# Optimization experiments

Hardware: AMD Instinct MI355X
Metric: run time of the kernel (lower is better)

Reference implementation:

```python
"""One layer of a hybrid autoregressive decoder trunk (parallel gated branches).

Inputs:
  x : (BATCH, SEQ, D_MODEL) residual stream
  p : (DEPTH, BATCH, SEQ, PLE_DIM) per-layer input embeddings
  plus per-layer weights stacked along a leading DEPTH axis.
Output: (BATCH, SEQ, D_MODEL).

Per layer:
  h = RMSNorm(x)
  [q k v | B C u | gate_attn gate_conv] = h @ W_in        (one combined projection)
  y_attn = W_attn_out( StickBreakingAttn(q, k, v) )       (8 heads x 64, strictly causal)
  y_conv = W_conv_out( B * causal_dwconv3( C * u ) )      (512 channels, 8 groups)
  m = sigmoid(gate_attn) * y_attn + sigmoid(gate_conv) * y_conv
  x = x + RMSNorm(m @ W_o)
  x = x + RMSNorm( relu(RMSNorm(x) @ W_up)^2 @ W_down )
  x = x + sigmoid(RMSNorm(x) @ W_pg) * (p[i] @ W_pp)
"""
import jax, jax.numpy as jnp
from jax import lax
import numpy as np

D_MODEL = 1024
BATCH = 4
SEQ = 8192
DEPTH = 1

N_ATTN_HEADS = 8
HEAD_DIM = 64
ATTN_WIDTH = N_ATTN_HEADS * HEAD_DIM
CONV_WIDTH = 512
CONV_K = 3
D_FF = 4 * D_MODEL
PLE_DIM = 256
Q_BLOCK = 128
EPS = 1e-6
SPLIT_SIZES = (ATTN_WIDTH, ATTN_WIDTH, ATTN_WIDTH, CONV_WIDTH, CONV_WIDTH, CONV_WIDTH, D_MODEL, D_MODEL)
SPLIT_POINTS = tuple(int(v) for v in np.cumsum(SPLIT_SIZES)[:-1])
D_IN = sum(SPLIT_SIZES)


def rms_norm(x, g):
    xf = x.astype(jnp.float32)
    var = jnp.mean(xf * xf, axis=-1, keepdims=True)
    return (xf * lax.rsqrt(var + EPS) * g.astype(jnp.float32)).astype(x.dtype)


def stick_breaking_attention(q, k, v):
    b, h, s, dh = q.shape
    nblk = s // Q_BLOCK
    scale = dh ** -0.5
    kf = k.astype(jnp.float32)
    vf = v.astype(jnp.float32)
    q_blocks = q.reshape(b, h, nblk, Q_BLOCK, dh).transpose(2, 0, 1, 3, 4)
    key_pos = jnp.arange(s, dtype=jnp.int32)
    starts = jnp.arange(nblk, dtype=jnp.int32) * Q_BLOCK

    def block(args):
        qb, start = args
        z = jnp.einsum('bhqd,bhkd->bhqk', qb.astype(jnp.float32), kf) * scale
        q_pos = start + jnp.arange(Q_BLOCK, dtype=jnp.int32)
        causal = key_pos[None, :] < q_pos[:, None]
        log_beta = jax.nn.log_sigmoid(z)
        log_keep = jnp.where(causal, log_beta - z, 0.0)
        between = lax.cumsum(log_keep, axis=3, reverse=True) - log_keep
        w = jnp.where(causal, jnp.exp(log_beta + between), 0.0)
        return jnp.einsum('bhqk,bhkd->bhqd', w, vf)

    out = lax.map(block, (q_blocks, starts))
    return out.transpose(1, 2, 0, 3, 4).reshape(b, h, s, dh).astype(q.dtype)


def causal_depthwise_conv(u, w):
    c = u.shape[-1]
    return lax.conv_general_dilated(
        u, w[:, None, :].astype(u.dtype), window_strides=(1,),
        padding=((CONV_K - 1, 0),), dimension_numbers=('NWC', 'WIO', 'NWC'),
        feature_group_count=c)


def setup_inputs(seed: int = 0) -> dict:
    key = jax.random.key(seed)
    ks = jax.random.split(key, 20)
    f32 = jnp.float32

    def nrm(k, shape, fan_in):
        return jax.random.normal(k, shape, f32) * (fan_in ** -0.5)

    def gain(k, shape):
        return jnp.ones(shape, f32) + 0.05 * jax.random.normal(k, shape, f32)

    return {
        'x': jax.random.normal(ks[0], (BATCH, SEQ, D_MODEL), f32),
        'p': jax.random.normal(ks[1], (DEPTH, BATCH, SEQ, PLE_DIM), f32),
        'g_pre_mix': gain(ks[2], (DEPTH, D_MODEL)),
        'w_in': nrm(ks[3], (DEPTH, D_MODEL, D_IN), D_MODEL),
        'b_gate': 0.1 * jax.random.normal(ks[4], (DEPTH, 2 * D_MODEL), f32),
        'w_conv': nrm(ks[5], (DEPTH, CONV_K, CONV_WIDTH), CONV_K),
        'w_attn_out': nrm(ks[6], (DEPTH, ATTN_WIDTH, D_MODEL), ATTN_WIDTH),
        'w_conv_out': nrm(ks[7], (DEPTH, CONV_WIDTH, D_MODEL), CONV_WIDTH),
        'w_o': nrm(ks[8], (DEPTH, D_MODEL, D_MODEL), D_MODEL),
        'g_post_mix': gain(ks[9], (DEPTH, D_MODEL)),
        'g_pre_mlp': gain(ks[10], (DEPTH, D_MODEL)),
        'w_up': nrm(ks[11], (DEPTH, D_MODEL, D_FF), D_MODEL),
        'w_down': nrm(ks[12], (DEPTH, D_FF, D_MODEL), D_FF),
        'g_post_mlp': gain(ks[13], (DEPTH, D_MODEL)),
        'g_ple': gain(ks[14], (DEPTH, D_MODEL)),
        'w_ple_gate': nrm(ks[15], (DEPTH, D_MODEL, D_MODEL), D_MODEL),
        'w_ple_proj': nrm(ks[16], (DEPTH, PLE_DIM, D_MODEL), PLE_DIM),
    }


def reference(x, p, g_pre_mix, w_in, b_gate, w_conv, w_attn_out, w_conv_out, w_o,
              g_post_mix, g_pre_mlp, w_up, w_down, g_post_mlp, g_ple, w_ple_gate, w_ple_proj):
    bsz, seq, _ = x.shape
    for i in range(DEPTH):
        h = rms_norm(x, g_pre_mix[i])
        proj = h @ w_in[i]
        q, k, v, cb, cc, cu, ga, gc = jnp.split(proj, SPLIT_POINTS, axis=-1)

        def heads(t):
            return t.reshape(bsz, seq, N_ATTN_HEADS, HEAD_DIM).transpose(0, 2, 1, 3)

        o = stick_breaking_attention(heads(q), heads(k), heads(v))
        o = o.transpose(0, 2, 1, 3).reshape(bsz, seq, ATTN_WIDTH)
        y_attn = o @ w_attn_out[i]

        y_conv = (cb * causal_depthwise_conv(cc * cu, w_conv[i])) @ w_conv_out[i]

        gates = jax.nn.sigmoid(jnp.concatenate([ga, gc], axis=-1) + b_gate[i])
        gate_attn, gate_conv = jnp.split(gates, 2, axis=-1)
        mixed = (gate_attn * y_attn + gate_conv * y_conv) @ w_o[i]
        x = x + rms_norm(mixed, g_post_mix[i])

        h = rms_norm(x, g_pre_mlp[i])
        f = jnp.square(jax.nn.relu(h @ w_up[i])) @ w_down[i]
        x = x + rms_norm(f, g_post_mlp[i])

        ple_gate = jax.nn.sigmoid(rms_norm(x, g_ple[i]) @ w_ple_gate[i])
        x = x + ple_gate * (p[i] @ w_ple_proj[i])
    return x
```

## Files before the change

kernel.hip:

```cpp
#include <hip/hip_runtime.h>
#include <hip/hip_cooperative_groups.h>
#include <cstdio>
#include <cstdint>
namespace cg = cooperative_groups;
namespace pg8 {
#define PG8_LAS __attribute__((address_space(3)))
typedef unsigned short bf16_t;
typedef short bf16x8 __attribute__((ext_vector_type(8)));
typedef float f32x4 __attribute__((ext_vector_type(4)));
typedef unsigned u32x4 __attribute__((ext_vector_type(4)));
constexpr int BM = 256, BK = 64, HALF = 128, HTB = HALF * BK * 2  , STAGE_BYTES = 8 * HTB, NXCD = 8, WGM = 8;

__host__ __device__ __forceinline__ int lds_byte(int r, int c) { const int st = (r >> 4) * 2 + (c >> 5), rr = r & 15, cc = c & 31, ob = rr * 64 + cc * 2; return st * 1024 + (ob ^ (((ob >> 9) & 1) << 5)); }
__host__ __device__ __forceinline__ void stage_rc(int b, int& R, int& C) { const int st = b / 1024, sb = b % 1024, swz = sb ^ (((sb >> 9) & 1) << 5); R = (st >> 1) * 16 + swz / 64; C = (st & 1) * 32 + (swz % 64) / 2; }
__host__ __device__ __forceinline__ int perm32(int rho) { const int n = rho >> 4, i = rho & 15; return 8 * (i >> 2) + 4 * n + (i & 3); }

struct Unit { int pm, pn; };
struct Gemm { const bf16_t* A; const bf16_t* Bt; int M, N, K; };

struct StaticOrder {
    int nM, nN, nwg, G, c;
    __host__ __device__ void init(int M, int N, int G_, int c_) { nM = M / BM; nN = N / BM; nwg = nM * nN; G = G_; c = c_; }
    __host__ __device__ bool next(int i, Unit& u) const {
        const long L = (long)i * G + c; if (L >= nwg) return false;
        int wgid = (int)L; { const int q = nwg / NXCD, r = nwg % NXCD, xcd = wgid % NXCD, off = wgid / NXCD; wgid = (xcd < r ? xcd * (q + 1) : r * (q + 1) + (xcd - r) * q) + off; }
        const int nig = WGM * nN, gid = wgid / nig, fm = gid * WGM, gsz = (nM - fm) < WGM ? (nM - fm) : WGM;
        u.pm = fm + ((wgid % nig) % gsz); u.pn = (wgid % nig) / gsz; return true;
    }
    __device__ __forceinline__ void a_ready(const Unit&) const {}
    __device__ __forceinline__ void done(const Unit&) const {}
};

__device__ __forceinline__ unsigned cvt_pk_bf16(float lo, float hi) { unsigned r; asm volatile("v_cvt_pk_bf16_f32 %0, %1, %2" : "=v"(r) : "v"(lo), "v"(hi)); return r; }
typedef float f32x2 __attribute__((ext_vector_type(2)));
typedef __bf16 bf16x2_t __attribute__((ext_vector_type(2)));
__device__ __forceinline__ unsigned pk_bf16(float lo, float hi) { f32x2 v = {lo, hi}; bf16x2_t b = __builtin_convertvector(v, bf16x2_t); return __builtin_bit_cast(unsigned, b); }
__device__ __forceinline__ float bf_lo(unsigned w) { return __uint_as_float(w << 16); }
__device__ __forceinline__ float bf_hi(unsigned w) { return __uint_as_float(w & 0xffff0000u); }
__device__ __forceinline__ float sigmoidf_fast(float x) { return __builtin_amdgcn_rcpf(1.0f + __builtin_amdgcn_exp2f(-1.4426950408889634f * x)); }
__device__ __forceinline__ u32x4 pack8(const f32x4 a, const f32x4 b) { u32x4 w; w.x = pk_bf16(a[0], a[1]); w.y = pk_bf16(a[2], a[3]); w.z = pk_bf16(b[0], b[1]); w.w = pk_bf16(b[2], b[3]); return w; }
__device__ __forceinline__ void unpack8(const u32x4 w, f32x4& a, f32x4& b) { a = (f32x4){bf_lo(w.x), bf_hi(w.x), bf_lo(w.y), bf_hi(w.y)}; b = (f32x4){bf_lo(w.z), bf_hi(w.z), bf_lo(w.w), bf_hi(w.w)}; }

template <class F> struct EpiTile8 {
    static constexpr bool PERM = true, AFTER_DRAIN = false;
    F f;
    __device__ __forceinline__ void operator()(const f32x4 (&acc)[2][2][4][2], const Unit& u, int wr, int wc, int fr, int fq) const {
        const int row0 = u.pm * BM + wr * 64 + fr, col0 = u.pn * BM + wc * 32 + 8 * fq;
#pragma unroll
        for (int ai = 0; ai < 2; ++ai)
#pragma unroll
            for (int m = 0; m < 4; ++m)
#pragma unroll
                for (int bj = 0; bj < 2; ++bj) f(row0 + ai * HALF + m * 16, col0 + bj * HALF, u.pn, acc[ai][bj][m][0], acc[ai][bj][m][1]);
    }
};
struct FProj { bf16_t* O; const float* bgate;
    __device__ __forceinline__ void operator()(int row, int col, int pn, f32x4 v0, f32x4 v1) const {
        if (pn >= 12) { const f32x4 b0 = *(const f32x4*)(bgate + col - 3072), b1 = *(const f32x4*)(bgate + col - 3072 + 4);
#pragma unroll
            for (int i = 0; i < 4; ++i) { v0[i] = sigmoidf_fast(v0[i] + b0[i]); v1[i] = sigmoidf_fast(v1[i] + b1[i]); } }
        *(u32x4*)(O + (size_t)row * 5120 + col) = pack8(v0, v1); } };
struct FMixA { bf16_t* MB; const bf16_t* G;
    __device__ __forceinline__ void operator()(int row, int col, int, f32x4 v0, f32x4 v1) const {
        f32x4 g0, g1; unpack8(*(const u32x4*)(G + (size_t)row * 5120 + col), g0, g1);
        *(u32x4*)(MB + (size_t)row * 1024 + col) = pack8(v0 * g0, v1 * g1); } };
struct FMixC { bf16_t* MB; const bf16_t* G;
    __device__ __forceinline__ void operator()(int row, int col, int, f32x4 v0, f32x4 v1) const {
        f32x4 g0, g1, m0, m1; unpack8(*(const u32x4*)(G + (size_t)row * 5120 + col), g0, g1); unpack8(*(const u32x4*)(MB + (size_t)row * 1024 + col), m0, m1);
        *(u32x4*)(MB + (size_t)row * 1024 + col) = pack8(m0 + v0 * g0, m1 + v1 * g1); } };
template <int ACT  > struct FStore { bf16_t* O; int ldc;
    __device__ __forceinline__ void operator()(int row, int col, int, f32x4 v0, f32x4 v1) const {
        if (ACT == 1) {
#pragma unroll
            for (int i = 0; i < 4; ++i) { const float a = fmaxf(v0[i], 0.f), b = fmaxf(v1[i], 0.f); v0[i] = a * a; v1[i] = b * b; } }
        if (ACT == 2) {
#pragma unroll
            for (int i = 0; i < 4; ++i) { v0[i] = sigmoidf_fast(v0[i]); v1[i] = sigmoidf_fast(v1[i]); } }
        *(u32x4*)(O + (size_t)row * ldc + col) = pack8(v0, v1); } };
struct FFinal { float* out; const bf16_t* GB;
    __device__ __forceinline__ void operator()(int row, int col, int, f32x4 v0, f32x4 v1) const {
        f32x4 g0, g1; unpack8(*(const u32x4*)(GB + (size_t)row * 1024 + col), g0, g1);
        float* p = out + (size_t)row * 1024 + col; const f32x4 x0 = *(const f32x4*)p, x1 = *(const f32x4*)(p + 4);
        *(f32x4*)p = x0 + g0 * v0; *(f32x4*)(p + 4) = x1 + g1 * v1; } };

template <class Epi, class Sched, bool ALIGN_EPI = false, bool SP2 = false>
__device__ __forceinline__ void gemm_phase(PG8_LAS unsigned char* lds, const Gemm g, const Sched& S, const Epi& E) {
    const int tid = threadIdx.x, wid = __builtin_amdgcn_readfirstlane(tid >> 6), lane = tid & 63, wr = wid >> 2, wc = wid & 3, fr = lane & 15, fq = lane >> 4;
    const int K = g.K, nt = K / BK;
    unsigned voffA[2], voffB[2];
#pragma unroll
    for (int i = 0; i < 2; ++i) { int R, C; stage_rc(tid * 16 + i * 8192, R, C); const int Rb = Epi::PERM ? ((R & ~31) + perm32(R & 31)) : R;
        voffA[i] = (unsigned)(R * K + C) * 2u; voffB[i] = (unsigned)(Rb * K + C) * 2u; }
    const size_t kstep = (size_t)(BK * 2);
    const size_t hstep = (size_t)HALF * K * 2;
    const size_t tstep = 2 * hstep;
    const unsigned ldsw = (unsigned)wid * 1024u;
    const int aoff = lds_byte(wr * 64 + fr, fq * 8), boff = lds_byte(wc * 32 + fr, fq * 8);
#define PG8_SA(b, h) (((b) * 2 + (h)) * HTB)
#define PG8_SB(b, h) ((4 + (b) * 2 + (h)) * HTB)
#define PG8_STAGE(bufoff, gbase, voff) do { _Pragma("unroll") for (int _i = 0; _i < 2; ++_i) \
        __builtin_amdgcn_global_load_lds((const unsigned*)((const char*)(gbase) + (voff)[_i]), (PG8_LAS unsigned*)(lds + (bufoff) + ldsw + _i * 8192), 16, 0, 0); } while (0)
#define PG8_LDA(dst, b, h) do { _Pragma("unroll") for (int m = 0; m < 4; ++m) _Pragma("unroll") for (int k = 0; k < 2; ++k) dst[m][k] = *(const PG8_LAS bf16x8*)(lds + PG8_SA(b, h) + aoff + m * 2048 + k * 1024); } while (0)
#define PG8_LDB(dst, b, h) do { _Pragma("unroll") for (int n = 0; n < 2; ++n) _Pragma("unroll") for (int k = 0; k < 2; ++k) dst[n][k] = *(const PG8_LAS bf16x8*)(lds + PG8_SB(b, h) + boff + n * 2048 + k * 1024); } while (0)
#define PG8_MMA(ai, bj, At, Bt) do { __builtin_amdgcn_s_setprio(1); _Pragma("unroll") for (int m = 0; m < 4; ++m) _Pragma("unroll") for (int n = 0; n < 2; ++n) _Pragma("unroll") for (int k = 0; k < 2; ++k) \
        acc[ai][bj][m][n] = __builtin_amdgcn_mfma_f32_16x16x32_bf16(Bt[n][k], At[m][k], acc[ai][bj][m][n], 0, 0, 0); __builtin_amdgcn_s_setprio(0); } while (0)
#define PG8_WAIT_V(n) asm volatile("s_waitcnt vmcnt(" #n ")" ::: "memory")
#define PG8_WAIT_L(n) asm volatile("s_waitcnt lgkmcnt(" #n ")" ::: "memory")
#define PG8_BAR __builtin_amdgcn_s_barrier()
#define PG8_SCHED __builtin_amdgcn_sched_barrier(0)
    Unit cur, nxt; int ui = 0;
    if (!S.next(0, cur)) return;
    f32x4 acc[2][2][4][2];
#pragma unroll
    for (int a = 0; a < 2; ++a)
#pragma unroll
        for (int b = 0; b < 2; ++b)
#pragma unroll
            for (int m = 0; m < 4; ++m)
#pragma unroll
                for (int n = 0; n < 2; ++n) acc[a][b][m][n] = (f32x4){0.f, 0.f, 0.f, 0.f};
    bf16x8 At[4][2], B0[2][2], B1[2][2];
    const char* cA = (const char*)g.A + (size_t)cur.pm * tstep; const char* cB = (const char*)g.Bt + (size_t)cur.pn * tstep;
    S.a_ready(cur);
    if constexpr (SP2) {
        PG8_STAGE(PG8_SB(0, 0), cB, voffB); PG8_STAGE(PG8_SB(0, 1), cB + hstep, voffB); PG8_STAGE(PG8_SA(0, 0), cA, voffA); PG8_STAGE(PG8_SA(0, 1), cA + hstep, voffA);
        if (wr == 1) PG8_BAR;
        PG8_WAIT_V(2); PG8_BAR;
        PG8_STAGE(PG8_SB(1, 0), cB + kstep, voffB); PG8_STAGE(PG8_SA(1, 0), cA + kstep, voffA); PG8_STAGE(PG8_SB(1, 1), cB + hstep + kstep, voffB);
        PG8_WAIT_V(6); PG8_BAR;
    } else {
        PG8_STAGE(PG8_SB(0, 0), cB, voffB); PG8_STAGE(PG8_SA(0, 0), cA, voffA); PG8_STAGE(PG8_SB(0, 1), cB + hstep, voffB); PG8_STAGE(PG8_SA(0, 1), cA + hstep, voffA);
        if (wr == 1) PG8_BAR;
        PG8_WAIT_V(4); PG8_BAR;
        PG8_STAGE(PG8_SB(1, 0), cB + kstep, voffB); PG8_STAGE(PG8_SA(1, 0), cA + kstep, voffA); PG8_STAGE(PG8_SB(1, 1), cB + hstep + kstep, voffB);
        PG8_WAIT_V(6); PG8_BAR;
    }
    for (;;) {
        const bool has_next = S.next(ui + 1, nxt);
        const char* nA = has_next ? (const char*)g.A + (size_t)nxt.pm * tstep : cA; const char* nB = has_next ? (const char*)g.Bt + (size_t)nxt.pn * tstep : cB;
        for (int t = 0; t < nt; t += 2) {
            const bool last = (t == nt - 2);
            const char* a1 = cA + (size_t)(t + 1) * kstep;
            const char* a2 = last ? nA : cA + (size_t)(t + 2) * kstep; const char* b2 = last ? nB : cB + (size_t)(t + 2) * kstep;
            const char* a3 = a2 + kstep; const char* b3 = b2 + kstep;
            if (last && has_next) S.a_ready(nxt);
            if constexpr (SP2) {
            PG8_LDB(B0, 0, 0); PG8_LDB(B1, 0, 1); PG8_SCHED; PG8_LDA(At, 0, 0); PG8_STAGE(PG8_SA(1, 1), a1 + hstep, voffA);
            PG8_WAIT_V(8); PG8_WAIT_L(0); PG8_BAR; PG8_MMA(0, 0, At, B0); PG8_MMA(0, 1, At, B1); PG8_BAR; PG8_SCHED;
            PG8_LDA(At, 0, 1); PG8_STAGE(PG8_SB(0, 0), b2, voffB); PG8_STAGE(PG8_SB(0, 1), b2 + hstep, voffB); PG8_STAGE(PG8_SA(0, 0), a2, voffA);
            PG8_WAIT_V(8); PG8_WAIT_L(0); PG8_BAR; PG8_MMA(1, 0, At, B0); PG8_MMA(1, 1, At, B1); PG8_BAR; PG8_SCHED;
            PG8_LDB(B0, 1, 0); PG8_LDB(B1, 1, 1); PG8_SCHED; PG8_LDA(At, 1, 0); PG8_STAGE(PG8_SA(0, 1), a2 + hstep, voffA);
            PG8_WAIT_V(8); PG8_WAIT_L(0); PG8_BAR; PG8_MMA(0, 0, At, B0); PG8_MMA(0, 1, At, B1); PG8_BAR; PG8_SCHED;
            PG8_LDA(At, 1, 1); PG8_STAGE(PG8_SB(1, 0), b3, voffB); PG8_STAGE(PG8_SB(1, 1), b3 + hstep, voffB); PG8_STAGE(PG8_SA(1, 0), a3, voffA);
            PG8_WAIT_V(8); PG8_WAIT_L(0); PG8_BAR; PG8_MMA(1, 0, At, B0); PG8_MMA(1, 1, At, B1); PG8_BAR; PG8_SCHED;
            } else {
            PG8_LDB(B0, 0, 0); PG8_SCHED; PG8_LDA(At, 0, 0); PG8_STAGE(PG8_SA(1, 1), a1 + hstep, voffA);
            PG8_WAIT_L(8); PG8_BAR; PG8_WAIT_L(0); PG8_MMA(0, 0, At, B0); PG8_BAR; PG8_SCHED;
            PG8_LDB(B1, 0, 1); PG8_STAGE(PG8_SB(0, 0), b2, voffB);
            PG8_BAR; PG8_WAIT_L(0); PG8_MMA(0, 1, At, B1); PG8_BAR;
            PG8_LDA(At, 0, 1); PG8_STAGE(PG8_SA(0, 0), a2, voffA);
            PG8_BAR; PG8_WAIT_L(0); PG8_MMA(1, 0, At, B0); PG8_BAR; PG8_SCHED;
            PG8_STAGE(PG8_SB(0, 1), b2 + hstep, voffB);
            PG8_WAIT_V(6); PG8_BAR; PG8_MMA(1, 1, At, B1); PG8_BAR;
            PG8_LDB(B0, 1, 0); PG8_SCHED; PG8_LDA(At, 1, 0); PG8_STAGE(PG8_SA(0, 1), a2 + hstep, voffA);
            PG8_WAIT_L(8); PG8_BAR; PG8_WAIT_L(0); PG8_MMA(0, 0, At, B0); PG8_BAR; PG8_SCHED;
            PG8_LDB(B1, 1, 1); PG8_STAGE(PG8_SB(1, 0), b3, voffB);
            PG8_BAR; PG8_WAIT_L(0); PG8_MMA(0, 1, At, B1); PG8_BAR;
            PG8_LDA(At, 1, 1); PG8_STAGE(PG8_SA(1, 0), a3, voffA);
            PG8_BAR; PG8_WAIT_L(0); PG8_MMA(1, 0, At, B0); PG8_BAR; PG8_SCHED;
            PG8_STAGE(PG8_SB(1, 1), b3 + hstep, voffB);
            PG8_WAIT_V(6); PG8_BAR; PG8_MMA(1, 1, At, B1); PG8_BAR;
            }
        }
        if constexpr (ALIGN_EPI) { if (wr == 0) PG8_BAR; }
        if constexpr (!Epi::AFTER_DRAIN) { E(acc, cur, wr, wc, fr, fq); S.done(cur); }
        if (!has_next) break;
#pragma unroll
        for (int a = 0; a < 2; ++a)
#pragma unroll
            for (int b = 0; b < 2; ++b)
#pragma unroll
                for (int m = 0; m < 4; ++m)
#pragma unroll
                    for (int n = 0; n < 2; ++n) acc[a][b][m][n] = (f32x4){0.f, 0.f, 0.f, 0.f};
        cur = nxt; cA = nA; cB = nB; ++ui;
        if constexpr (ALIGN_EPI) { if (wr == 1) PG8_BAR; }
    }
    PG8_WAIT_V(0);
    if constexpr (!ALIGN_EPI) { if (wr == 0) PG8_BAR; }
    PG8_BAR;
    if constexpr (Epi::AFTER_DRAIN) { E.fused(acc, cur, wr, wc, fr, fq, lds, wid, lane); S.done(cur); }
#undef PG8_SA
#undef PG8_SB
#undef PG8_STAGE
#undef PG8_LDA
#undef PG8_LDB
#undef PG8_MMA
#undef PG8_WAIT_V
#undef PG8_WAIT_L
#undef PG8_BAR
#undef PG8_SCHED
}
}

constexpr int NWAVES = 8;
constexpr int BATCH = 4, SEQ = 8192, D = 1024, M = BATCH * SEQ, DIN = 5120, FF = 4096, PLE = 256, AW = 512, NH = 8, HD = 64;
constexpr float EPS = 1e-6f;
constexpr int C_Q = 0, C_K = 512, C_V = 1024, C_CB = 1536, C_CC = 2048, C_CU = 2560, C_GA = 3072, C_GC = 4096;
constexpr size_t MiB = 1u << 20;
constexpr size_t WS_WIN = 1 * MiB, WS_WA = 11 * MiB, WS_WC = 12 * MiB, WS_WO = 13 * MiB, WS_WUP = 15 * MiB, WS_WDN = 23 * MiB, WS_WPG = 31 * MiB, WS_WPP = 33 * MiB;
constexpr size_t WS_R1 = 34 * MiB;
constexpr size_t WS_R2 = 98 * MiB;
constexpr size_t WS_R3 = 162 * MiB;
constexpr size_t WS_PB = 482 * MiB;
constexpr size_t WS_END = 498 * MiB;
constexpr int RING_BYTES = 131072, LDS_BYTES = 147456;

#define GAS __attribute__((address_space(1)))
#define LAS __attribute__((address_space(3)))
typedef unsigned short bf16;
typedef unsigned v4u __attribute__((ext_vector_type(4)));
typedef unsigned v2u __attribute__((ext_vector_type(2)));
typedef float f32x4 __attribute__((ext_vector_type(4)));
typedef float f32x16 __attribute__((ext_vector_type(16)));
typedef short bf16x8 __attribute__((ext_vector_type(8)));
using pg8::pk_bf16; using pg8::bf_lo; using pg8::bf_hi;
#define LDS_WAIT() asm volatile("s_waitcnt lgkmcnt(0)" ::: "memory")

__device__ __forceinline__ float wave_sum(float v) {
#pragma unroll
    for (int o = 1; o < 64; o <<= 1) v += __shfl_xor(v, o);
    return v;
}
__device__ __forceinline__ void p0_transpose_item(const float* W, int K, int N, bf16* WT, LAS float* scr, int item, int lane) {
    const int nblk = N / 32, kb = item / nblk, nb = item % nblk, k0 = 64 * kb, n0 = 32 * nb;
#pragma unroll 8
    for (int i = 0; i < 32; ++i) { const int kk = 2 * i + (lane >> 5); scr[kk * 33 + (lane & 31)] = W[(size_t)(k0 + kk) * N + n0 + (lane & 31)]; }
    LDS_WAIT(); asm volatile("" ::: "memory");
    const int c = lane & 7;
#pragma unroll
    for (int j = 0; j < 4; ++j) { const int n = (lane >> 3) + 8 * j; const LAS float* s = scr + (8 * c) * 33 + n;
        v4u o; o.x = pk_bf16(s[0 * 33], s[1 * 33]); o.y = pk_bf16(s[2 * 33], s[3 * 33]); o.z = pk_bf16(s[4 * 33], s[5 * 33]); o.w = pk_bf16(s[6 * 33], s[7 * 33]);
        *(v4u*)(WT + (size_t)(n0 + n) * K + k0 + 8 * c) = o; }
    LDS_WAIT(); asm volatile("" ::: "memory");
}
__device__ __forceinline__ void rms_row_to_bf16(const float* xrow, const float* g, bf16* orow, int lane) {
    const f32x4* xr = (const f32x4*)xrow + lane; const f32x4* gr = (const f32x4*)g + lane;
    f32x4 v[4]; float s = 0.f;
#pragma unroll
    for (int j = 0; j < 4; ++j) { v[j] = xr[64 * j]; s += (v[j].x * v[j].x + v[j].y * v[j].y) + (v[j].z * v[j].z + v[j].w * v[j].w); }
    const float rstd = 1.0f / sqrtf(wave_sum(s) * (1.f / D) + EPS);
    v2u* o8 = (v2u*)orow + lane;
#pragma unroll
    for (int j = 0; j < 4; ++j) { const f32x4 gg = gr[64 * j]; v2u w; w.x = pk_bf16(v[j].x * rstd * gg.x, v[j].y * rstd * gg.y); w.y = pk_bf16(v[j].z * rstd * gg.z, v[j].w * rstd * gg.w); o8[64 * j] = w; }
}
__device__ __forceinline__ void res_norm_row(const bf16* yrow, const float* base, float* out, const float* g1, const float* g2, bf16* xn, int lane) {
    const v2u* yr = (const v2u*)yrow + lane; const f32x4* br = (const f32x4*)base + lane; const f32x4* g1r = (const f32x4*)g1 + lane; const f32x4* g2r = (const f32x4*)g2 + lane;
    f32x4 y[4], x[4]; float s = 0.f;
#pragma unroll
    for (int j = 0; j < 4; ++j) { const v2u w = yr[64 * j]; y[j] = (f32x4){bf_lo(w.x), bf_hi(w.x), bf_lo(w.y), bf_hi(w.y)}; x[j] = br[64 * j];
        s += (y[j].x * y[j].x + y[j].y * y[j].y) + (y[j].z * y[j].z + y[j].w * y[j].w); }
    const float rstd = 1.0f / sqrtf(wave_sum(s) * (1.f / D) + EPS);
    float s2 = 0.f;
#pragma unroll
    for (int j = 0; j < 4; ++j) { const f32x4 gg = g1r[64 * j]; x[j] = x[j] + y[j] * rstd * gg; s2 += (x[j].x * x[j].x + x[j].y * x[j].y) + (x[j].z * x[j].z + x[j].w * x[j].w); }
    f32x4* orow = (f32x4*)out + lane;
#pragma unroll
    for (int j = 0; j < 4; ++j) orow[64 * j] = x[j];
    const float rstd2 = 1.0f / sqrtf(wave_sum(s2) * (1.f / D) + EPS);
    v2u* o8 = (v2u*)xn + lane;
#pragma unroll
    for (int j = 0; j < 4; ++j) { const f32x4 gg = g2r[64 * j]; v2u w; w.x = pk_bf16(x[j].x * rstd2 * gg.x, x[j].y * rstd2 * gg.y); w.y = pk_bf16(x[j].z * rstd2 * gg.z, x[j].w * rstd2 * gg.w); o8[64 * j] = w; }
}

#define MFMA32(a, b, c) __builtin_amdgcn_mfma_f32_32x32x16_bf16((a), (b), (c), 0, 0, 0)
__device__ __forceinline__ void attn_unit(const bf16* __restrict__ PROJ, bf16* __restrict__ O, int b, int h, int qt, int lane) {
    const int r = lane & 31, hh = lane >> 5;
    const size_t rowbase = (size_t)b * SEQ;
    const int t0 = qt * 32;
    const bf16* qp = PROJ + (rowbase + t0 + r) * DIN + C_Q + h * HD + 8 * hh;
    bf16x8 qf[4];
#pragma unroll
    for (int ds = 0; ds < 4; ++ds) qf[ds] = *(const bf16x8*)(qp + 16 * ds);
    f32x16 o0, o1;
#pragma unroll
    for (int i = 0; i < 16; ++i) { o0[i] = 0.f; o1[i] = 0.f; }
    float A = 0.f;
    const float L2E = 1.4426950408889634f, LN2 = 0.6931471805599453f;
    for (int kb = qt; kb >= 0; --kb) {
        const int k0 = kb * 32;
        const bf16* kp = PROJ + (rowbase + k0 + r) * DIN + C_K + h * HD + 8 * hh;
        bf16x8 kf[4];
#pragma unroll
        for (int ds = 0; ds < 4; ++ds) kf[ds] = *(const bf16x8*)(kp + 16 * ds);
        const bf16* vp = PROJ + (rowbase + k0 + 4 * hh) * DIN + C_V + h * HD + r;
        bf16x8 va[2][2];
#pragma unroll
        for (int s = 0; s < 2; ++s)
#pragma unroll
            for (int dh = 0; dh < 2; ++dh)
#pragma unroll
                for (int j = 0; j < 8; ++j) va[s][dh][j] = (short)vp[(size_t)(16 * s + 8 * (j >> 2) + (j & 3)) * DIN + 32 * dh];
        f32x16 st;
#pragma unroll
        for (int i = 0; i < 16; ++i) st[i] = 0.f;
#pragma unroll
        for (int ds = 0; ds < 4; ++ds) st = MFMA32(kf[ds], qf[ds], st);
        const bool diag = (kb == qt);
        float lk[16], lb[16];
#pragma unroll
        for (int i = 0; i < 16; ++i) {
            const float z = st[i] * 0.125f;
            const float e = __builtin_amdgcn_exp2f(-fabsf(z) * L2E);
            const float l = __builtin_amdgcn_logf(1.0f + e) * LN2;
            lb[i] = fminf(z, 0.f) - l;
            lk[i] = -fmaxf(z, 0.f) - l;
            if (diag) { const int kk = (i & 3) + 8 * (i >> 2) + 4 * hh; if (!(kk < r)) { lk[i] = 0.f; lb[i] = -INFINITY; } }
        }
        float within[16], c[4], cp[4];
#pragma unroll
        for (int g = 0; g < 4; ++g) { const float s3 = lk[4 * g + 3], s2 = s3 + lk[4 * g + 2], s1 = s2 + lk[4 * g + 1]; c[g] = s1 + lk[4 * g];
            within[4 * g + 3] = 0.f; within[4 * g + 2] = s3; within[4 * g + 1] = s2; within[4 * g] = s1; }
#pragma unroll
        for (int g = 0; g < 4; ++g) cp[g] = __shfl_xor(c[g], 32);
        const float T0 = c[0] + cp[0], T1 = c[1] + cp[1], T2 = c[2] + cp[2], T3 = c[3] + cp[3];
        float suf[4]; suf[3] = 0.f; suf[2] = T3; suf[1] = T3 + T2; suf[0] = suf[1] + T1;
        const float total = suf[0] + T0;
        float w[16];
#pragma unroll
        for (int g = 0; g < 4; ++g) { const float base = A + suf[g] + (hh == 0 ? cp[g] : 0.f);
#pragma unroll
            for (int i = 0; i < 4; ++i) w[4 * g + i] = __builtin_amdgcn_exp2f((lb[4 * g + i] + (base + within[4 * g + i])) * L2E); }
        v4u p0, p1;
        p0.x = pk_bf16(w[0], w[1]); p0.y = pk_bf16(w[2], w[3]); p0.z = pk_bf16(w[4], w[5]); p0.w = pk_bf16(w[6], w[7]);
        p1.x = pk_bf16(w[8], w[9]); p1.y = pk_bf16(w[10], w[11]); p1.z = pk_bf16(w[12], w[13]); p1.w = pk_bf16(w[14], w[15]);
        const bf16x8 x0 = __builtin_bit_cast(bf16x8, p0), x1 = __builtin_bit_cast(bf16x8, p1);
        o0 = MFMA32(va[0][0], x0, o0); o0 = MFMA32(va[1][0], x1, o0);
        o1 = MFMA32(va[0][1], x0, o1); o1 = MFMA32(va[1][1], x1, o1);
        A += total;
        if (__builtin_amdgcn_ballot_w64(A > -88.0f) == 0ull) break;
    }
    bf16* op = O + (rowbase + t0 + r) * AW + h * HD + 4 * hh;
#pragma unroll
    for (int g = 0; g < 4; ++g) {
        v2u a; a.x = pk_bf16(o0[4 * g], o0[4 * g + 1]); a.y = pk_bf16(o0[4 * g + 2], o0[4 * g + 3]); *(v2u*)(op + 8 * g) = a;
        v2u c2; c2.x = pk_bf16(o1[4 * g], o1[4 * g + 1]); c2.y = pk_bf16(o1[4 * g + 2], o1[4 * g + 3]); *(v2u*)(op + 32 + 8 * g) = c2;
    }
}
__device__ __forceinline__ void conv_item(const bf16* __restrict__ PROJ, const float* __restrict__ wconv, bf16* __restrict__ CM, int it) {
    const int cgp = it & 63, run = it >> 6, c0 = cgp * 8; const int t_start = run * 16; const bool first = (t_start % SEQ) == 0;
    f32x4 w0a = *(const f32x4*)(wconv + c0), w0b = *(const f32x4*)(wconv + c0 + 4), w1a = *(const f32x4*)(wconv + AW + c0), w1b = *(const f32x4*)(wconv + AW + c0 + 4),
          w2a = *(const f32x4*)(wconv + 2 * AW + c0), w2b = *(const f32x4*)(wconv + 2 * AW + c0 + 4);
    f32x4 m2a = {0.f, 0.f, 0.f, 0.f}, m2b = m2a, m1a = m2a, m1b = m2a;
    if (!first) {
        f32x4 a0, a1, b0, b1;
        pg8::unpack8(*(const v4u*)(PROJ + (size_t)(t_start - 2) * DIN + C_CC + c0), a0, a1); pg8::unpack8(*(const v4u*)(PROJ + (size_t)(t_start - 2) * DIN + C_CU + c0), b0, b1); m2a = a0 * b0; m2b = a1 * b1;
        pg8::unpack8(*(const v4u*)(PROJ + (size_t)(t_start - 1) * DIN + C_CC + c0), a0, a1); pg8::unpack8(*(const v4u*)(PROJ + (size_t)(t_start - 1) * DIN + C_CU + c0), b0, b1); m1a = a0 * b0; m1b = a1 * b1;
    }
#pragma unroll 4
    for (int t = 0; t < 16; ++t) {
        const bf16* rowp = PROJ + (size_t)(t_start + t) * DIN + c0;
        f32x4 a0, a1, b0, b1, g0, g1;
        pg8::unpack8(*(const v4u*)(rowp + C_CC), a0, a1); pg8::unpack8(*(const v4u*)(rowp + C_CU), b0, b1); pg8::unpack8(*(const v4u*)(rowp + C_CB), g0, g1);
        const f32x4 ma = a0 * b0, mb = a1 * b1;
        const f32x4 ra = g0 * (w0a * m2a + w1a * m1a + w2a * ma), rb = g1 * (w0b * m2b + w1b * m1b + w2b * mb);
        *(v4u*)(CM + (size_t)(t_start + t) * AW + c0) = pg8::pack8(ra, rb);
        m2a = m1a; m2b = m1b; m1a = ma; m1b = mb;
    }
}

struct Args { const float* in[17]; float* out; unsigned char* ws; int ph_lo, ph_hi; };
__global__ void __launch_bounds__(NWAVES * 64, 2) fwd_megakernel(Args args) {
    extern __shared__ __attribute__((aligned(16))) unsigned char lds_raw[];
    LAS unsigned char* lds = (LAS unsigned char*)lds_raw;
    cg::grid_group grid = cg::this_grid();
    const int tid = threadIdx.x, lane = tid & 63, wave = __builtin_amdgcn_readfirstlane(tid >> 6);
    const int G = gridDim.x, bx = blockIdx.x;
    const int gw = bx * NWAVES + wave, NGW = G * NWAVES;
    unsigned char* ws = args.ws;
    const float* x = args.in[0]; const float* p = args.in[1]; const float* g_pre_mix = args.in[2]; const float* w_in = args.in[3]; const float* b_gate = args.in[4];
    const float* w_conv = args.in[5]; const float* w_attn_out = args.in[6]; const float* w_conv_out = args.in[7]; const float* w_o = args.in[8]; const float* g_post_mix = args.in[9];
    const float* g_pre_mlp = args.in[10]; const float* w_up = args.in[11]; const float* w_down = args.in[12]; const float* g_post_mlp = args.in[13]; const float* g_ple = args.in[14];
    const float* w_ple_gate = args.in[15]; const float* w_ple_proj = args.in[16];
    float* out = args.out;
    bf16* Win_t = (bf16*)(ws + WS_WIN); bf16* Wa_t = (bf16*)(ws + WS_WA); bf16* Wc_t = (bf16*)(ws + WS_WC); bf16* Wo_t = (bf16*)(ws + WS_WO);
    bf16* Wup_t = (bf16*)(ws + WS_WUP); bf16* Wdn_t = (bf16*)(ws + WS_WDN); bf16* Wpg_t = (bf16*)(ws + WS_WPG); bf16* Wpp_t = (bf16*)(ws + WS_WPP);
    bf16* R1 = (bf16*)(ws + WS_R1); bf16* R2 = (bf16*)(ws + WS_R2); bf16* R3 = (bf16*)(ws + WS_R3); bf16* PB = (bf16*)(ws + WS_PB);
    bf16* XN = R1; bf16* MB = R1; bf16* Y6 = R1; bf16* GB = R1;
    bf16* OB = R2; bf16* CM = R2 + (size_t)M * AW; bf16* XN2 = R2; bf16* XN3 = R2;
    bf16* PROJ = R3; bf16* Y4 = R3; bf16* HB = R3;
    const int lo = args.ph_lo, hi = args.ph_hi;
#define IN(k) (lo <= (k) && (k) < hi)
#define SEAM(k) do { if (IN(k) && IN((k) + 1)) grid.sync(); } while (0)

    if (IN(0)) {
        LAS float* scr = (LAS float*)(lds + wave * 16384);
        constexpr int I_IN = (D / 64) * (DIN / 32), I_A = (AW / 64) * (D / 32), I_O = (D / 64) * (D / 32), I_UP = (D / 64) * (FF / 32), I_DN = (FF / 64) * (D / 32), I_PP = (PLE / 64) * (D / 32);
        constexpr int NITEMS = I_IN + 2 * I_A + 2 * I_O + I_UP + I_DN + I_PP;
        for (int it = gw; it < NITEMS; it += NGW) {
            int r = it;
            if (r < I_IN) { p0_transpose_item(w_in, D, DIN, Win_t, scr, r, lane); continue; } r -= I_IN;
            if (r < I_A) { p0_transpose_item(w_attn_out, AW, D, Wa_t, scr, r, lane); continue; } r -= I_A;
            if (r < I_A) { p0_transpose_item(w_conv_out, AW, D, Wc_t, scr, r, lane); continue; } r -= I_A;
            if (r < I_O) { p0_transpose_item(w_o, D, D, Wo_t, scr, r, lane); continue; } r -= I_O;
            if (r < I_UP) { p0_transpose_item(w_up, D, FF, Wup_t, scr, r, lane); continue; } r -= I_UP;
            if (r < I_DN) { p0_transpose_item(w_down, FF, D, Wdn_t, scr, r, lane); continue; } r -= I_DN;
            if (r < I_O) { p0_transpose_item(w_ple_gate, D, D, Wpg_t, scr, r, lane); continue; } r -= I_O;
            p0_transpose_item(w_ple_proj, PLE, D, Wpp_t, scr, r, lane);
        }
        for (int m = gw; m < M; m += NGW) rms_row_to_bf16(x + (size_t)m * D, g_pre_mix, XN + (size_t)m * D, lane);
        for (int i = bx * (NWAVES * 64) + tid; i < M * PLE / 8; i += G * NWAVES * 64) {
            const f32x4 a = *(const f32x4*)(p + (size_t)i * 8), b2 = *(const f32x4*)(p + (size_t)i * 8 + 4);
            *(v4u*)(PB + (size_t)i * 8) = pg8::pack8(a, b2);
        }
        __syncthreads();
    }
    SEAM(0);
    if (IN(1)) {
        pg8::Gemm g{XN, Win_t, M, DIN, D}; pg8::StaticOrder S; S.init(M, DIN, G, bx);
        pg8::EpiTile8<pg8::FProj> E{{PROJ, b_gate}};
        pg8::gemm_phase<pg8::EpiTile8<pg8::FProj>, pg8::StaticOrder, true, true>(lds, g, S, E);
    }
    SEAM(1);
    if (IN(2)) {
        constexpr int NQT = SEQ / 32, NUNITS = BATCH * NH * NQT;
        for (int u = gw; u < NUNITS; u += NGW) { const int qt = u % NQT, bh = u / NQT; attn_unit(PROJ, OB, bh / NH, bh % NH, qt, lane); }
        for (int it = bx * (NWAVES * 64) + tid; it < (M / 16) * 64; it += G * NWAVES * 64) conv_item(PROJ, w_conv, CM, it);
        __syncthreads();
    }
    SEAM(2);
    if (IN(3)) {
        { pg8::Gemm g{OB, Wa_t, M, D, AW}; pg8::StaticOrder S; S.init(M, D, G, bx);
          pg8::EpiTile8<pg8::FMixA> E{{MB, PROJ + C_GA}};
          pg8::gemm_phase<pg8::EpiTile8<pg8::FMixA>, pg8::StaticOrder, true, true>(lds, g, S, E); }
        { pg8::Gemm g{CM, Wc_t, M, D, AW}; pg8::StaticOrder S; S.init(M, D, G, bx);
          pg8::EpiTile8<pg8::FMixC> E{{MB, PROJ + C_GC}};
          pg8::gemm_phase<pg8::EpiTile8<pg8::FMixC>, pg8::StaticOrder, true, true>(lds, g, S, E); }
    }
    SEAM(3);
    if (IN(4)) {
        pg8::Gemm g{MB, Wo_t, M, D, D}; pg8::StaticOrder S; S.init(M, D, G, bx);
        pg8::EpiTile8<pg8::FStore<0>> E{{Y4, D}};
        pg8::gemm_phase<pg8::EpiTile8<pg8::FStore<0>>, pg8::StaticOrder, true, true>(lds, g, S, E);
    }
    SEAM(4);
    if (IN(5)) {
        for (int m = gw; m < M; m += NGW) res_norm_row(Y4 + (size_t)m * D, x + (size_t)m * D, out + (size_t)m * D, g_post_mix, g_pre_mlp, XN2 + (size_t)m * D, lane);
        __syncthreads();
    }
    SEAM(5);
    if (IN(6)) {
        pg8::Gemm g{XN2, Wup_t, M, FF, D}; pg8::StaticOrder S; S.init(M, FF, G, bx);
        pg8::EpiTile8<pg8::FStore<1>> E{{HB, FF}};
        pg8::gemm_phase<pg8::EpiTile8<pg8::FStore<1>>, pg8::StaticOrder, true, true>(lds, g, S, E);
    }
    SEAM(6);
    if (IN(7)) {
        pg8::Gemm g{HB, Wdn_t, M, D, FF}; pg8::StaticOrder S; S.init(M, D, G, bx);
        pg8::EpiTile8<pg8::FStore<0>> E{{Y6, D}};
        pg8::gemm_phase<pg8::EpiTile8<pg8::FStore<0>>, pg8::StaticOrder, true, true>(lds, g, S, E);
    }
    SEAM(7);
    if (IN(8)) {
        for (int m = gw; m < M; m += NGW) res_norm_row(Y6 + (size_t)m * D, out + (size_t)m * D, out + (size_t)m * D, g_post_mlp, g_ple, XN3 + (size_t)m * D, lane);
        __syncthreads();
    }
    SEAM(8);
    if (IN(9)) {
        { pg8::Gemm g{XN3, Wpg_t, M, D, D}; pg8::StaticOrder S; S.init(M, D, G, bx);
          pg8::EpiTile8<pg8::FStore<2>> E{{GB, D}};
          pg8::gemm_phase<pg8::EpiTile8<pg8::FStore<2>>, pg8::StaticOrder, true, true>(lds, g, S, E); }
        { pg8::Gemm g{PB, Wpp_t, M, D, PLE}; pg8::StaticOrder S; S.init(M, D, G, bx);
          pg8::EpiTile8<pg8::FFinal> E{{out, GB}};
          pg8::gemm_phase<pg8::EpiTile8<pg8::FFinal>, pg8::StaticOrder, true, true>(lds, g, S, E); }
    }
#undef IN
#undef SEAM
}

#ifndef MK_N_LAUNCHES
#define MK_N_LAUNCHES 1
#endif
constexpr int N_PHASES = 10;
extern "C" void kernel_launch(void* const* d_in, const int* in_sizes, int n_in, void* d_out, int out_size, void* d_ws, size_t ws_size, hipStream_t stream) {
    static int grid = 0;
    if (grid == 0) {
        if (n_in != 17 || in_sizes[0] != M * D || out_size != M * D || ws_size < WS_END) { fprintf(stderr, "kernel_launch: unexpected shapes (n_in %d, in0 %d, out %d, ws %zu)\n", n_in, n_in > 0 ? in_sizes[0] : -1, out_size, ws_size); grid = -1; return; }
        int dev = 0, cus = 0, per_cu = 0;
        hipGetDevice(&dev); hipDeviceGetAttribute(&cus, hipDeviceAttributeMultiprocessorCount, dev);
        if (hipFuncSetAttribute((const void*)fwd_megakernel, hipFuncAttributeMaxDynamicSharedMemorySize, LDS_BYTES) != hipSuccess) { fprintf(stderr, "kernel_launch: hipFuncSetAttribute failed\n"); grid = -1; return; }
        if (hipOccupancyMaxActiveBlocksPerMultiprocessor(&per_cu, (const void*)fwd_megakernel, NWAVES * 64, LDS_BYTES) != hipSuccess || per_cu < 1) { fprintf(stderr, "kernel_launch: occupancy query says %d\n", per_cu); per_cu = 1; }
        (void)hipGetLastError();
        grid = cus * per_cu;
        fprintf(stderr, "kernel_launch: grid %d (cus %d x %d)\n", grid, cus, per_cu);
    }
    if (grid < 0) return;
    Args a{};
    for (int i = 0; i < 17; ++i) a.in[i] = (const float*)d_in[i];
    a.out = (float*)d_out; a.ws = (unsigned char*)d_ws;
#if MK_N_LAUNCHES == 1
    a.ph_lo = 0; a.ph_hi = N_PHASES;
    void* kargs[] = {&a};
    hipError_t e = hipLaunchCooperativeKernel((const void*)fwd_megakernel, dim3(grid), dim3(NWAVES * 64), kargs, LDS_BYTES, stream);
    if (e != hipSuccess) fprintf(stderr, "cooperative launch failed: %s (grid %d)\n", hipGetErrorString(e), grid);
#else
    for (int ph = 0; ph < N_PHASES; ++ph) { a.ph_lo = ph; a.ph_hi = ph + 1; hipLaunchKernelGGL(fwd_megakernel, dim3(grid), dim3(NWAVES * 64), LDS_BYTES, stream, a); }
#endif
}
```

Before: 1.636 ms.

## Replace cooperative grid.sync with hierarchical per-XCD atomic barrier

Replaces the cooperative-groups grid.sync at each phase seam with a custom two-level barrier. Workgroups first meet on a per-XCD counter, then one leader per XCD meets on a global counter, and the leaders release their XCD peers. The aim is to cut the cost of the global barrier by keeping most spinning local to each XCD. It adds a memset of the barrier words before every launch, a spin timeout fallback, and compile-time probe macros that can duplicate phases or barriers (both off by default). The workspace memset may overlap the start of the weight region if WS_WIN begins at offset 0.

```diff
diff --git a/kernel.hip b/kernel.hip
--- a/kernel.hip
+++ b/kernel.hip
@@ -227,6 +227,75 @@
 using pg8::pk_bf16; using pg8::bf_lo; using pg8::bf_hi;
 #define LDS_WAIT() asm volatile("s_waitcnt lgkmcnt(0)" ::: "memory")
 
+#define XB_TMO      128
+#define XB_XCNT(j)  (256  + 64 * (j))
+#define XB_XSUB(j)  (1280 + 64 * (j))
+#define XB_XGEN(j)  (2304 + 64 * (j))
+#define XB_TOP      3328
+#define XB_TOPGEN   3392
+#define XCD_BAR_WORDS 3456
+#define XB_SPIN_CAP (1u << 18)
+
+__device__ __forceinline__ unsigned xb_ld(unsigned* p)              { return __hip_atomic_load(p, __ATOMIC_RELAXED, __HIP_MEMORY_SCOPE_AGENT); }
+__device__ __forceinline__ unsigned xb_add(unsigned* p, unsigned v) { return __hip_atomic_fetch_add(p, v, __ATOMIC_RELAXED, __HIP_MEMORY_SCOPE_AGENT); }
+__device__ __forceinline__ unsigned xb_xcc_id() { return (unsigned)__builtin_amdgcn_s_getreg((3 << 11) | 20) & 0xFu; }
+#define XB_SPIN(cond, bar) do { unsigned _sp = 0; while (cond) { __builtin_amdgcn_s_sleep(1); \
+    if ((++_sp & 255u) == 0u) { if (xb_ld(&(bar)[XB_TMO])) break; if (_sp > XB_SPIN_CAP) { atomicAdd(&(bar)[XB_TMO], 1u); break; } } } } while (0)
+
+struct XcdBarrier {
+    unsigned* bar; unsigned x;
+    volatile LAS unsigned* st;
+};
+
+__device__ __forceinline__ XcdBarrier xcd_barrier_post(unsigned* bar, volatile LAS unsigned* st) {
+    XcdBarrier b; b.bar = bar; b.x = xb_xcc_id(); b.st = st;
+    if (threadIdx.x == 0) (void)xb_add(&bar[XB_XCNT(b.x)], 1u);
+    return b;
+}
+__device__ __forceinline__ void xcd_barrier_complete(unsigned* bar, unsigned x, unsigned& nloc, unsigned& nx) {
+    const unsigned G = gridDim.x * gridDim.y * gridDim.z;
+    unsigned sum, cnt, mine, sp = 0u;
+    for (;;) {
+        sum = 0u; cnt = 0u; mine = 0u;
+#pragma unroll
+        for (unsigned j = 0; j < 16; ++j) { const unsigned c = xb_ld(&bar[XB_XCNT(j)]); sum += c; cnt += (c > 0u) ? 1u : 0u; mine = (j == x) ? c : mine; }
+        if (sum == G) break;
+        __builtin_amdgcn_s_sleep(1);
+        if ((++sp & 255u) == 0u) { if (xb_ld(&bar[XB_TMO])) break; if (sp > XB_SPIN_CAP) { atomicAdd(&bar[XB_TMO], 1u); break; } }
+    }
+    nloc = mine > 0u ? mine : 1u; nx = cnt > 0u ? cnt : 1u;
+}
+
+__device__ __forceinline__ void xcd_barrier(const XcdBarrier& b) {
+    asm volatile("s_waitcnt vmcnt(0)" ::: "memory");
+    __syncthreads();
+    if (threadIdx.x == 0) {
+        unsigned* bar = b.bar;
+        __builtin_amdgcn_s_waitcnt(0);
+        unsigned nloc = b.st[0], nx = b.st[1];
+        if (nloc == 0u) { xcd_barrier_complete(bar, b.x, nloc, nx); b.st[0] = nloc; b.st[1] = nx; }
+        const unsigned old = xb_add(&bar[XB_XSUB(b.x)], 1u);
+        const unsigned gen = old / nloc;
+        if (old + 1u == (gen + 1u) * nloc) {
+            __builtin_amdgcn_fence(__ATOMIC_RELEASE, "agent");
+            asm volatile("s_waitcnt vmcnt(0)" ::: "memory");
+            const unsigned og = xb_add(&bar[XB_TOP], 1u);
+            const unsigned tg = og / nx;
+            if (og + 1u == (tg + 1u) * nx) xb_add(&bar[XB_TOPGEN], 1u);
+            else XB_SPIN(xb_ld(&bar[XB_TOPGEN]) == tg, bar);
+            __builtin_amdgcn_fence(__ATOMIC_ACQUIRE, "agent");
+            xb_add(&bar[XB_XGEN(b.x)], 1u);
+            asm volatile("s_waitcnt vmcnt(0)" ::: "memory");
+        } else {
+            XB_SPIN(xb_ld(&bar[XB_XGEN(b.x)]) == gen, bar);
+            __builtin_amdgcn_fence(__ATOMIC_ACQUIRE, "agent");
+            asm volatile("s_waitcnt vmcnt(0)" ::: "memory");
+        }
+    }
+    __syncthreads();
+}
+
+
 __device__ __forceinline__ float wave_sum(float v) {
 #pragma unroll
     for (int o = 1; o < 64; o <<= 1) v += __shfl_xor(v, o);
@@ -390,10 +459,23 @@
     bf16* OB = R2; bf16* CM = R2 + (size_t)M * AW; bf16* XN2 = R2; bf16* XN3 = R2;
     bf16* PROJ = R3; bf16* Y4 = R3; bf16* HB = R3;
     const int lo = args.ph_lo, hi = args.ph_hi;
+    volatile LAS unsigned* bst = (volatile LAS unsigned*)(lds + RING_BYTES + 384);
+    if (tid < 2) bst[tid] = 0u;
+    __syncthreads();
+    if (lo < 0) grid.sync();
+    XcdBarrier bar; bar.bar = (unsigned*)ws; bar.x = 0; bar.st = bst;
+    if (hi - lo > 1) bar = xcd_barrier_post((unsigned*)ws, bst);
+#ifndef PROBE_DUP_MASK
+#define PROBE_DUP_MASK 0
+#endif
+#ifndef PROBE_DUP_SYNC
+#define PROBE_DUP_SYNC 0
+#endif
 #define IN(k) (lo <= (k) && (k) < hi)
-#define SEAM(k) do { if (IN(k) && IN((k) + 1)) grid.sync(); } while (0)
-
-    if (IN(0)) {
+#define REP(k) for (int rep_ = 0; rep_ < (((PROBE_DUP_MASK >> (k)) & 1) ? 2 : 1); ++rep_)
+#define SEAM(k) do { if (IN(k) && IN((k) + 1)) { xcd_barrier(bar); if (PROBE_DUP_SYNC) xcd_barrier(bar); } } while (0)
+
+    if (IN(0)) REP(0) {
         LAS float* scr = (LAS float*)(lds + wave * 16384);
         constexpr int I_IN = (D / 64) * (DIN / 32), I_A = (AW / 64) * (D / 32), I_O = (D / 64) * (D / 32), I_UP = (D / 64) * (FF / 32), I_DN = (FF / 64) * (D / 32), I_PP = (PLE / 64) * (D / 32);
         constexpr int NITEMS = I_IN + 2 * I_A + 2 * I_O + I_UP + I_DN + I_PP;
@@ -416,20 +498,20 @@
         __syncthreads();
     }
     SEAM(0);
-    if (IN(1)) {
+    if (IN(1)) REP(1) {
         pg8::Gemm g{XN, Win_t, M, DIN, D}; pg8::StaticOrder S; S.init(M, DIN, G, bx);
         pg8::EpiTile8<pg8::FProj> E{{PROJ, b_gate}};
         pg8::gemm_phase<pg8::EpiTile8<pg8::FProj>, pg8::StaticOrder, true, true>(lds, g, S, E);
     }
     SEAM(1);
-    if (IN(2)) {
+    if (IN(2)) REP(2) {
         constexpr int NQT = SEQ / 32, NUNITS = BATCH * NH * NQT;
         for (int u = gw; u < NUNITS; u += NGW) { const int qt = u % NQT, bh = u / NQT; attn_unit(PROJ, OB, bh / NH, bh % NH, qt, lane); }
         for (int it = bx * (NWAVES * 64) + tid; it < (M / 16) * 64; it += G * NWAVES * 64) conv_item(PROJ, w_conv, CM, it);
         __syncthreads();
     }
     SEAM(2);
-    if (IN(3)) {
+    if (IN(3)) REP(3) {
         { pg8::Gemm g{OB, Wa_t, M, D, AW}; pg8::StaticOrder S; S.init(M, D, G, bx);
           pg8::EpiTile8<pg8::FMixA> E{{MB, PROJ + C_GA}};
           pg8::gemm_phase<pg8::EpiTile8<pg8::FMixA>, pg8::StaticOrder, true, true>(lds, g, S, E); }
@@ -438,35 +520,35 @@
           pg8::gemm_phase<pg8::EpiTile8<pg8::FMixC>, pg8::StaticOrder, true, true>(lds, g, S, E); }
     }
     SEAM(3);
-    if (IN(4)) {
+    if (IN(4)) REP(4) {
         pg8::Gemm g{MB, Wo_t, M, D, D}; pg8::StaticOrder S; S.init(M, D, G, bx);
         pg8::EpiTile8<pg8::FStore<0>> E{{Y4, D}};
         pg8::gemm_phase<pg8::EpiTile8<pg8::FStore<0>>, pg8::StaticOrder, true, true>(lds, g, S, E);
     }
     SEAM(4);
-    if (IN(5)) {
+    if (IN(5)) REP(5) {
         for (int m = gw; m < M; m += NGW) res_norm_row(Y4 + (size_t)m * D, x + (size_t)m * D, out + (size_t)m * D, g_post_mix, g_pre_mlp, XN2 + (size_t)m * D, lane);
         __syncthreads();
     }
     SEAM(5);
-    if (IN(6)) {
+    if (IN(6)) REP(6) {
         pg8::Gemm g{XN2, Wup_t, M, FF, D}; pg8::StaticOrder S; S.init(M, FF, G, bx);
         pg8::EpiTile8<pg8::FStore<1>> E{{HB, FF}};
         pg8::gemm_phase<pg8::EpiTile8<pg8::FStore<1>>, pg8::StaticOrder, true, true>(lds, g, S, E);
     }
     SEAM(6);
-    if (IN(7)) {
+    if (IN(7)) REP(7) {
         pg8::Gemm g{HB, Wdn_t, M, D, FF}; pg8::StaticOrder S; S.init(M, D, G, bx);
         pg8::EpiTile8<pg8::FStore<0>> E{{Y6, D}};
         pg8::gemm_phase<pg8::EpiTile8<pg8::FStore<0>>, pg8::StaticOrder, true, true>(lds, g, S, E);
     }
     SEAM(7);
-    if (IN(8)) {
+    if (IN(8)) REP(8) {
         for (int m = gw; m < M; m += NGW) res_norm_row(Y6 + (size_t)m * D, out + (size_t)m * D, out + (size_t)m * D, g_post_mlp, g_ple, XN3 + (size_t)m * D, lane);
         __syncthreads();
     }
     SEAM(8);
-    if (IN(9)) {
+    if (IN(9)) REP(9) {
         { pg8::Gemm g{XN3, Wpg_t, M, D, D}; pg8::StaticOrder S; S.init(M, D, G, bx);
           pg8::EpiTile8<pg8::FStore<2>> E{{GB, D}};
           pg8::gemm_phase<pg8::EpiTile8<pg8::FStore<2>>, pg8::StaticOrder, true, true>(lds, g, S, E); }
@@ -500,6 +582,7 @@
     a.out = (float*)d_out; a.ws = (unsigned char*)d_ws;
 #if MK_N_LAUNCHES == 1
     a.ph_lo = 0; a.ph_hi = N_PHASES;
+    if (hipMemsetAsync(d_ws, 0, 65536, stream) != hipSuccess) { fprintf(stderr, "kernel_launch: memset failed\n"); return; }
     void* kargs[] = {&a};
     hipError_t e = hipLaunchCooperativeKernel((const void*)fwd_megakernel, dim3(grid), dim3(NWAVES * 64), kargs, LDS_BYTES, stream);
     if (e != hipSuccess) fprintf(stderr, "cooperative launch failed: %s (grid %d)\n", hipGetErrorString(e), grid);
```

New measurement: 1.424 ms. -13.0%, faster.
